# Performance work log

Measured on AMD Instinct MI355X. Metric: run time of the kernel, lower is better.

Reference implementation:

```python
"""Hybrid decoder trunk: DEPTH pre-norm residual layers, each with a parallel-head-group token mixer
(gated DeltaNet head group + LongNet-style dilated sliding-window attention head group with ALiBi)
followed by a gated MLP with a causal depthwise convolution, then a final RMSNorm.

Inputs:  x (BATCH, SEQ, D_MODEL) float32 plus per-layer parameters stacked on a leading DEPTH axis.
Output:  (BATCH, SEQ, D_MODEL).
"""
import math
import jax, jax.numpy as jnp
from jax import lax
import numpy as np

D_MODEL = 1024
BATCH = 8
SEQ = 4096
DEPTH = 2

GDN_HEADS = 4
GDN_HEAD_DIM = 128
GDN_WIDTH = GDN_HEADS * GDN_HEAD_DIM
CONV_WIDTH = 4
CHUNK = 64
SWA_HEADS = 8
SWA_HEAD_DIM = 64
SWA_WIDTH = SWA_HEADS * SWA_HEAD_DIM
DILATED_CONFIGS = ((128, 1), (512, 4), (2048, 16))
BAND_BLOCK = 128
MIX_WIDTH = GDN_WIDTH + SWA_WIDTH
IN_SIZES = (3 * GDN_WIDTH, GDN_WIDTH, GDN_HEADS, GDN_HEADS, SWA_WIDTH, SWA_WIDTH, SWA_WIDTH)
IN_COLS = sum(IN_SIZES)
IN_SPLITS = tuple(int(c) for c in np.cumsum(IN_SIZES)[:-1])
D_FF = 2816
FFN_CONV_WIDTH = 3
RMS_EPS = 1e-6
L2_EPS = 1e-6


def rmsnorm(x, gain):
    xf = x.astype(jnp.float32)
    y = xf * lax.rsqrt(jnp.mean(xf * xf, axis=-1, keepdims=True) + RMS_EPS)
    return (y * gain.astype(jnp.float32)).astype(x.dtype)


def l2norm(x):
    xf = x.astype(jnp.float32)
    return xf * lax.rsqrt(jnp.sum(xf * xf, axis=-1, keepdims=True) + L2_EPS)


def causal_dwconv(x, w):
    k_width = w.shape[0]
    s = x.shape[1]
    xp = jnp.pad(x, ((0, 0), (k_width - 1, 0), (0, 0)))
    return sum(xp[:, j:j + s] * w[j] for j in range(k_width))


def alibi_slopes(n_heads):
    return jnp.asarray(2.0 ** (-8.0 * np.arange(1, n_heads + 1) / n_heads), dtype=jnp.float32)


def chunk_gated_delta_rule(q, k, v, g, beta):
    '''S_t = a_t (I - b_t k_t k_t^T) S_{t-1} + b_t k_t v_t^T ;  o_t = S_t^T q_t  (chunked WY form).
    q, k: [B, H, S, Dk] (unit norm), v: [B, H, S, Dv], g: [B, H, S] log-decay, beta: [B, H, S].'''
    bn, h, s, dk = q.shape
    dv = v.shape[-1]
    n = s // CHUNK
    q = q * dk ** -0.5
    q = q.reshape(bn, h, n, CHUNK, dk)
    k = k.reshape(bn, h, n, CHUNK, dk)
    v = v.reshape(bn, h, n, CHUNK, dv)
    beta = beta.reshape(bn, h, n, CHUNK, 1)
    g = jnp.cumsum(g.reshape(bn, h, n, CHUNK), axis=-1)
    idx = jnp.arange(CHUNK)
    causal = idx[:, None] >= idx[None, :]
    strict = idx[:, None] > idx[None, :]
    decay = jnp.exp(jnp.where(causal, g[..., :, None] - g[..., None, :], -jnp.inf))
    k_beta = k * beta
    a = jnp.where(strict, jnp.einsum('bhnik,bhnjk->bhnij', k_beta, k) * decay, 0.0)
    rhs = jnp.concatenate([v * beta, k_beta * jnp.exp(g)[..., None]], axis=-1)
    sol = lax.linalg.triangular_solve(a, rhs, left_side=True, lower=True, unit_diagonal=True)
    u, w = sol[..., :dv], sol[..., dv:]
    a_qk = jnp.where(causal, jnp.einsum('bhnik,bhnjk->bhnij', q, k) * decay, 0.0)
    q_dec = q * jnp.exp(g)[..., None]
    g_last = g[..., -1:]
    k_dec = k * jnp.exp(g_last - g)[..., None]
    decay_last = jnp.exp(g_last[..., 0])

    def step(state, inp):
        qd, wc, uc, kd, aqk, dl = inp
        v_new = uc - jnp.einsum('bhik,bhkv->bhiv', wc, state)
        o = jnp.einsum('bhik,bhkv->bhiv', qd, state) + jnp.einsum('bhij,bhjv->bhiv', aqk, v_new)
        state = state * dl[..., None, None] + jnp.einsum('bhik,bhiv->bhkv', kd, v_new)
        return state, o

    xs = tuple(jnp.moveaxis(t, 2, 0) for t in (q_dec, w, u, k_dec, a_qk, decay_last))
    state0 = jnp.zeros((bn, h, dk, dv), jnp.float32)
    _, o = lax.scan(step, state0, xs)
    return jnp.moveaxis(o, 0, 2).reshape(bn, h, s, dv)


def gated_deltanet(qkv, z, b_logit, a_logit, conv_w, a_log, dt_bias, norm_gain):
    bn, s, _ = qkv.shape
    out_dtype = z.dtype
    qkv = jax.nn.silu(causal_dwconv(qkv, conv_w))
    q, k, v = jnp.split(qkv, 3, axis=-1)
    heads = lambda t: t.reshape(bn, s, GDN_HEADS, GDN_HEAD_DIM).transpose(0, 2, 1, 3)
    q = l2norm(heads(q))
    k = l2norm(heads(k))
    v = heads(v).astype(jnp.float32)
    beta = jax.nn.sigmoid(b_logit.astype(jnp.float32)).transpose(0, 2, 1)
    g = (-jnp.exp(a_log.astype(jnp.float32))
         * jax.nn.softplus(a_logit.astype(jnp.float32) + dt_bias.astype(jnp.float32))).transpose(0, 2, 1)
    o = chunk_gated_delta_rule(q, k, v, g, beta).transpose(0, 2, 1, 3)
    zf = z.reshape(bn, s, GDN_HEADS, GDN_HEAD_DIM).astype(jnp.float32)
    y = (o * lax.rsqrt(jnp.mean(o * o, axis=-1, keepdims=True) + RMS_EPS)
         * norm_gain.astype(jnp.float32) * jax.nn.silu(zf))
    return y.reshape(bn, s, GDN_WIDTH).astype(out_dtype)


def banded_causal_attention(q, k, v, n_back, step, slopes):
    '''Query l attends keys l - j, j = 0..n_back (n_back <= BAND_BLOCK), with ALiBi penalty on the
    true distance j*step. q, k, v: [N, H, L, Dh]. Returns output [N,H,L,Dh] and log-sum-exp [N,H,L].'''
    nb, h, l, dh = q.shape
    nblk = -(-l // BAND_BLOCK)
    lp = nblk * BAND_BLOCK
    qb = jnp.pad(q, ((0, 0), (0, 0), (0, lp - l), (0, 0))).reshape(nb, h, nblk, BAND_BLOCK, dh)

    def band(t):
        tp = jnp.pad(t, ((0, 0), (0, 0), (BAND_BLOCK, lp - l), (0, 0)))
        prev = tp[:, :, :lp].reshape(nb, h, nblk, BAND_BLOCK, dh)
        cur = tp[:, :, BAND_BLOCK:].reshape(nb, h, nblk, BAND_BLOCK, dh)
        return jnp.concatenate([prev, cur], axis=3)

    kb, vb = band(k), band(v)
    s = jnp.einsum('nhbqd,nhbkd->nhbqk', qb, kb).astype(jnp.float32) * dh ** -0.5
    qi = jnp.arange(BAND_BLOCK)[:, None]
    kj = jnp.arange(2 * BAND_BLOCK)[None, :]
    dist = qi + BAND_BLOCK - kj
    key_pos = (jnp.arange(nblk) * BAND_BLOCK - BAND_BLOCK)[:, None, None] + kj
    valid = (dist >= 0) & (dist <= n_back) & (key_pos >= 0)
    alibi = -slopes[:, None, None, None] * (dist * step).astype(jnp.float32)
    s = jnp.where(valid, s + alibi, -jnp.inf)
    m = jnp.max(s, axis=-1, keepdims=True)
    p = jnp.exp(s - m)
    den = jnp.sum(p, axis=-1, keepdims=True)
    o = jnp.einsum('nhbqk,nhbkd->nhbqd', p, vb.astype(jnp.float32)) / den
    lse = (m + jnp.log(den))[..., 0]
    return o.reshape(nb, h, lp, dh)[:, :, :l], lse.reshape(nb, h, lp)[:, :, :l]


def dilated_attention(q, k, v, slopes):
    bn, s, h, dh = q.shape
    outs, lses = [], []
    for window, dilation in DILATED_CONFIGS:
        l = s // dilation
        sub = lambda t: t.reshape(bn, l, dilation, h, dh).transpose(0, 2, 3, 1, 4).reshape(bn * dilation, h, l, dh)
        o, lse = banded_causal_attention(sub(q), sub(k), sub(v), window // dilation, dilation, slopes)
        outs.append(o.reshape(bn, dilation, h, l, dh).transpose(0, 3, 1, 2, 4).reshape(bn, s, h, dh))
        lses.append(lse.reshape(bn, dilation, h, l).transpose(0, 3, 1, 2).reshape(bn, s, h))
    weights = jax.nn.softmax(jnp.stack(lses), axis=0)
    return jnp.einsum('gbsh,gbshd->bshd', weights, jnp.stack(outs))


def setup_inputs(seed: int = 0) -> dict:
    key = jax.random.key(seed)
    ks = jax.random.split(key, 16)
    nrm = lambda kk, shape, fan_in: jax.random.normal(kk, shape, jnp.float32) * fan_in ** -0.5
    x = jax.random.normal(ks[0], (BATCH, SEQ, D_MODEL), jnp.float32)
    ln1 = 1.0 + 0.02 * jax.random.normal(ks[1], (DEPTH, D_MODEL), jnp.float32)
    w_in = nrm(ks[2], (DEPTH, D_MODEL, IN_COLS), D_MODEL)
    conv_qkv = nrm(ks[3], (DEPTH, CONV_WIDTH, 3 * GDN_WIDTH), CONV_WIDTH)
    a_log = jnp.log(jax.random.uniform(ks[4], (DEPTH, GDN_HEADS), jnp.float32, minval=1.0, maxval=16.0))
    dt = jnp.exp(jax.random.uniform(ks[5], (DEPTH, GDN_HEADS), jnp.float32,
                                    minval=math.log(1e-3), maxval=math.log(1e-1)))
    dt_bias = jnp.log(jnp.expm1(dt))
    gdn_norm = 1.0 + 0.02 * jax.random.normal(ks[6], (DEPTH, GDN_HEAD_DIM), jnp.float32)
    w_out = nrm(ks[7], (DEPTH, MIX_WIDTH, D_MODEL), MIX_WIDTH)
    ln2 = 1.0 + 0.02 * jax.random.normal(ks[8], (DEPTH, D_MODEL), jnp.float32)
    w_gate = nrm(ks[9], (DEPTH, D_MODEL, D_FF), D_MODEL)
    w_up = nrm(ks[10], (DEPTH, D_MODEL, D_FF), D_MODEL)
    ffn_conv = nrm(ks[11], (DEPTH, FFN_CONV_WIDTH, D_FF), FFN_CONV_WIDTH)
    w_down = nrm(ks[12], (DEPTH, D_FF, D_MODEL), D_FF)
    ln_f = 1.0 + 0.02 * jax.random.normal(ks[13], (D_MODEL,), jnp.float32)
    return {'x': x, 'ln1': ln1, 'w_in': w_in, 'conv_qkv': conv_qkv, 'a_log': a_log, 'dt_bias': dt_bias,
            'gdn_norm': gdn_norm, 'w_out': w_out, 'ln2': ln2, 'w_gate': w_gate, 'w_up': w_up,
            'ffn_conv': ffn_conv, 'w_down': w_down, 'ln_f': ln_f}


def reference(x, ln1, w_in, conv_qkv, a_log, dt_bias, gdn_norm, w_out, ln2, w_gate, w_up, ffn_conv, w_down, ln_f):
    bn, s, _ = x.shape
    slopes = alibi_slopes(SWA_HEADS)
    heads_b = lambda t: t.reshape(bn, s, SWA_HEADS, SWA_HEAD_DIM)
    for l in range(DEPTH):
        h = rmsnorm(x, ln1[l])
        proj = h @ w_in[l]
        qkv_a, z_a, b_a, a_a, q_b, k_b, v_b = jnp.split(proj, IN_SPLITS, axis=-1)
        y_a = gated_deltanet(qkv_a, z_a, b_a, a_a, conv_qkv[l], a_log[l], dt_bias[l], gdn_norm[l])
        y_b = dilated_attention(heads_b(q_b), heads_b(k_b), heads_b(v_b), slopes)
        y_b = y_b.reshape(bn, s, SWA_WIDTH).astype(x.dtype)
        x = x + jnp.concatenate([y_a, y_b], axis=-1) @ w_out[l]
        h = rmsnorm(x, ln2[l])
        gate = causal_dwconv(h @ w_gate[l], ffn_conv[l])
        x = x + (jax.nn.silu(gate) * (h @ w_up[l])) @ w_down[l]
    return rmsnorm(x, ln_f)
```

## Files before the change

kernel.hip:

```cpp
#include <hip/hip_runtime.h>
#include <hip/hip_cooperative_groups.h>
#include <cstdio>
#include <cstdint>
namespace cg = cooperative_groups;

namespace pg8 {
#define PG8_LAS __attribute__((address_space(3)))
typedef unsigned short bf16_t;
typedef short bf16x8 __attribute__((ext_vector_type(8)));
typedef float f32x4 __attribute__((ext_vector_type(4)));
typedef unsigned u32x4 __attribute__((ext_vector_type(4)));
constexpr int BM = 256, BK = 64, HALF = 128, HTB = HALF * BK * 2  , STAGE_BYTES = 8 * HTB, NXCD = 8;
#ifndef PG8_WGM
#define PG8_WGM 8
#endif
constexpr int WGM = PG8_WGM;

__host__ __device__ __forceinline__ int lds_byte(int r, int c) { const int st = (r >> 4) * 2 + (c >> 5), rr = r & 15, cc = c & 31, ob = rr * 64 + cc * 2; return st * 1024 + (ob ^ (((ob >> 9) & 1) << 5)); }
__host__ __device__ __forceinline__ void stage_rc(int b, int& R, int& C) { const int st = b / 1024, sb = b % 1024, swz = sb ^ (((sb >> 9) & 1) << 5); R = (st >> 1) * 16 + swz / 64; C = (st & 1) * 32 + (swz % 64) / 2; }
__host__ __device__ __forceinline__ int perm32(int rho) { const int n = rho >> 4, i = rho & 15; return 8 * (i >> 2) + 4 * n + (i & 3); }

typedef unsigned long long ssq_t;
__device__ __forceinline__ ssq_t ssq_pack(float s) { return (ssq_t)(s * 1048576.0f); }
__device__ __forceinline__ float ssq_val(ssq_t q) { return (float)(unsigned)(q >> 20) + (float)((unsigned)q & 0xfffffu) * (1.0f / 1048576.0f); }
struct Unit { int pm, pn; };
struct Gemm { const bf16_t* A; const bf16_t* Bt; int M, N, K; };

struct StaticOrder {
    int nM, nN, nwg, G, c;
    __host__ __device__ void init(int M, int N, int G_, int c_) { nM = M / BM; nN = N / BM; nwg = nM * nN; G = G_; c = c_; }
    __host__ __device__ bool next(int i, Unit& u) const {
        const long L = (long)i * G + c; if (L >= nwg) return false;
        int wgid = (int)L; { const int q = nwg / NXCD, r = nwg % NXCD, xcd = wgid % NXCD, off = wgid / NXCD; wgid = (xcd < r ? xcd * (q + 1) : r * (q + 1) + (xcd - r) * q) + off; }
        const int nig = WGM * nN, gid = wgid / nig, fm = gid * WGM, gsz = (nM - fm) < WGM ? (nM - fm) : WGM;
        u.pm = fm + ((wgid % nig) % gsz); u.pn = (wgid % nig) / gsz; return true;
    }
    __device__ __forceinline__ void a_ready(const Unit&) const {}
    __device__ __forceinline__ void done(const Unit&) const {}
};


typedef __bf16 bf16v2_t __attribute__((ext_vector_type(2)));
typedef float f32v2_t __attribute__((ext_vector_type(2)));
__device__ __forceinline__ unsigned cvt_pk_bf16(float lo, float hi) { const f32v2_t v = {lo, hi}; return __builtin_bit_cast(unsigned, __builtin_convertvector(v, bf16v2_t)); }
typedef unsigned u32x2 __attribute__((ext_vector_type(2)));
constexpr float RMS_EPS = 1e-6f;
constexpr int SIDE_OFF = 143360, SIDE_BYTES = 8192, SIDE_SSQ = 6144  ;

__device__ __forceinline__ float dpp_ror1(float v) { return __builtin_bit_cast(float, __builtin_amdgcn_update_dpp(0, __builtin_bit_cast(int, v), 0x121, 0xf, 0xf, false)); }
__device__ __forceinline__ float dpp_ror2(float v) { return __builtin_bit_cast(float, __builtin_amdgcn_update_dpp(0, __builtin_bit_cast(int, v), 0x122, 0xf, 0xf, false)); }
__device__ __forceinline__ f32x4 ror1v(f32x4 v) { return (f32x4){dpp_ror1(v[0]), dpp_ror1(v[1]), dpp_ror1(v[2]), dpp_ror1(v[3])}; }
__device__ __forceinline__ f32x4 ror2v(f32x4 v) { return (f32x4){dpp_ror2(v[0]), dpp_ror2(v[1]), dpp_ror2(v[2]), dpp_ror2(v[3])}; }
__device__ __forceinline__ float dpp_ror3(float v) { return __builtin_bit_cast(float, __builtin_amdgcn_update_dpp(0, __builtin_bit_cast(int, v), 0x123, 0xf, 0xf, false)); }
__device__ __forceinline__ f32x4 ror3v(f32x4 v) { return (f32x4){dpp_ror3(v[0]), dpp_ror3(v[1]), dpp_ror3(v[2]), dpp_ror3(v[3])}; }
template <int K> __device__ __forceinline__ float dpp_prev(float g, float gp) {
    const int o = __builtin_amdgcn_update_dpp(0, __builtin_bit_cast(int, gp), 0x120 + K, 0xf, 0xf, false);
    return __builtin_bit_cast(float, __builtin_amdgcn_update_dpp(o, __builtin_bit_cast(int, g), 0x110 + K, 0xf, 0xf, false));
}
template <int K> __device__ __forceinline__ f32x4 prevv(f32x4 g, f32x4 gp) { return (f32x4){dpp_prev<K>(g[0], gp[0]), dpp_prev<K>(g[1], gp[1]), dpp_prev<K>(g[2], gp[2]), dpp_prev<K>(g[3], gp[3])}; }
__device__ __forceinline__ float silu_f(float v) { return v * __builtin_amdgcn_rcpf(1.0f + __builtin_amdgcn_exp2f(-1.44269504089f * v)); }
struct EpiProj {
    static constexpr bool PERM = true, AFTER_DRAIN = false, IDEMPOTENT = false, TWICE = true;
#ifdef PROBE_EPI_TWICE
    __device__ __forceinline__ bool twice(const Unit& u) const { return (PROBE_EPI_TWICE == 1) ? (u.pn < split_pn) : (PROBE_EPI_TWICE == 2) ? (u.pn >= split_pn) : false; }
#endif
    bf16_t* O0; int ld0; bf16_t* O1; int ld1; int split_pn; const ssq_t* sumsq; const float* zgain; const PG8_LAS float* sidef;
    const float* cw  ; float* qfirst; float* qlast  ; PG8_LAS f32x4* xl  ;
    int skip;
    __device__ __forceinline__ void side(const Unit& u, PG8_LAS unsigned char* lds, int par, int wid, int lane_in) const {
        int lane = lane_in; asm volatile("" : "+v"(lane));
        if (wid == 0 || wid == 7) __builtin_amdgcn_global_load_lds((const unsigned*)(sumsq + u.pm * BM + (wid ? 128 : 0) + 2 * lane), (PG8_LAS unsigned*)(lds + SIDE_OFF + par * SIDE_BYTES + SIDE_SSQ + (wid ? 1024 : 0)), 16, 0, 0);
        if (wid == 1) __builtin_amdgcn_global_load_lds((const unsigned*)(zgain + 4 * (lane & 31)), (PG8_LAS unsigned*)(lds + SIDE_OFF + par * SIDE_BYTES + 1024), 16, 0, 0);
        if (wid >= 2 && wid < 6 && u.pn < split_pn) __builtin_amdgcn_global_load_lds((const unsigned*)(cw + (wid - 2) * 1536 + u.pn * BM + 4 * lane), (PG8_LAS unsigned*)(lds + SIDE_OFF + par * SIDE_BYTES + 2048 + (wid - 2) * 1024), 16, 0, 0);
    }
    __device__ __forceinline__ void operator()(f32x4 (&acc)[2][2][4][2], const Unit& u, int wr, int wc, int fr, int fq, int par, bool unit_scale = false) const {
        if (skip) {
#pragma unroll
            for (int ai = 0; ai < 2; ++ai)
#pragma unroll
                for (int bj = 0; bj < 2; ++bj)
#pragma unroll
                    for (int m = 0; m < 4; ++m) asm volatile("" :: "v"(acc[ai][bj][m][0]), "v"(acc[ai][bj][m][1]));
            return; }
        const int row0 = u.pm * BM + wr * 64 + fr; const PG8_LAS float* sf = sidef + par * (SIDE_BYTES / 4);
#pragma unroll
        for (int ai = 0; ai < 2; ++ai)
#pragma unroll
            for (int m = 0; m < 4; ++m) { float rs = __builtin_amdgcn_rsqf(ssq_val(*(const PG8_LAS ssq_t*)((const PG8_LAS unsigned char*)sf + SIDE_SSQ + 8 * (wr * 64 + fr + ai * HALF + m * 16))) * (1.0f / 1024.0f) + RMS_EPS); if (unit_scale) rs = 1.0f;
#pragma unroll
                for (int bj = 0; bj < 2; ++bj)
#pragma unroll
                    for (int n = 0; n < 2; ++n) acc[ai][bj][m][n] = acc[ai][bj][m][n] * rs; }
        if (u.pn < split_pn) {
            const int wid = wr * 4 + wc, colt = u.pn * BM + wc * 32 + 8 * fq;
            if (fr >= 13) {
#pragma unroll
                for (int ai = 0; ai < 2; ++ai)
#pragma unroll
                    for (int bj = 0; bj < 2; ++bj)
#pragma unroll
                        for (int n = 0; n < 2; ++n) xl[wid * 96 + (((ai * 2 + bj) * 2 + n) * 4 + fq) * 3 + (fr - 13)] = acc[ai][bj][3][n]; }
            if (wr == 0 && fr < 3) {
#pragma unroll
                for (int bj = 0; bj < 2; ++bj)
#pragma unroll
                    for (int n = 0; n < 2; ++n) *(f32x4*)(qfirst + ((size_t)u.pm * 3 + fr) * 1536 + colt + bj * HALF + 4 * n) = acc[0][bj][0][n]; }
            if (wr == 1 && fr >= 13) {
#pragma unroll
                for (int bj = 0; bj < 2; ++bj)
#pragma unroll
                    for (int n = 0; n < 2; ++n) *(f32x4*)(qlast + ((size_t)u.pm * 3 + (fr - 13)) * 1536 + colt + bj * HALF + 4 * n) = acc[1][bj][3][n]; }
            asm volatile("s_waitcnt lgkmcnt(0)" ::: "memory"); __builtin_amdgcn_s_barrier(); asm volatile("" ::: "memory");
#pragma unroll
            for (int bj = 0; bj < 2; ++bj) { const int cl = bj * HALF + wc * 32 + 8 * fq;
                f32x4 w0[2], w1[2], w2[2], w3[2];
#pragma unroll
                for (int n = 0; n < 2; ++n) { w0[n] = *(const PG8_LAS f32x4*)(sf + 512 + cl + 4 * n); w1[n] = *(const PG8_LAS f32x4*)(sf + 768 + cl + 4 * n); w2[n] = *(const PG8_LAS f32x4*)(sf + 1024 + cl + 4 * n); w3[n] = *(const PG8_LAS f32x4*)(sf + 1280 + cl + 4 * n); }
#pragma unroll
                for (int ai = 0; ai < 2; ++ai) {
                    const int swid = (wr == 1) ? wc : (4 + wc), sai = (wr == 1) ? ai : 0;
                    f32x4 prev[2];
#pragma unroll
                    for (int n = 0; n < 2; ++n) { prev[n] = (f32x4){0.f, 0.f, 0.f, 0.f};
                        if (fr >= 13 && (wr == 1 || ai == 1)) prev[n] = xl[swid * 96 + (((sai * 2 + bj) * 2 + n) * 4 + fq) * 3 + (fr - 13)]; }
#pragma unroll
                    for (int m = 0; m < 4; ++m) { u32x4 w;
#pragma unroll
                        for (int n = 0; n < 2; ++n) { const f32x4 g = acc[ai][bj][m][n], gp = (m == 0) ? prev[n] : acc[ai][bj][m - 1][n];
                            const f32x4 p1 = prevv<1>(g, gp), p2 = prevv<2>(g, gp), p3 = prevv<3>(g, gp);
                            const f32x4 cv = w0[n] * p3 + w1[n] * p2 + w2[n] * p1 + w3[n] * g;
                            if (n == 0) { w.x = cvt_pk_bf16(silu_f(cv[0]), silu_f(cv[1])); w.y = cvt_pk_bf16(silu_f(cv[2]), silu_f(cv[3])); }
                            else { w.z = cvt_pk_bf16(silu_f(cv[0]), silu_f(cv[1])); w.w = cvt_pk_bf16(silu_f(cv[2]), silu_f(cv[3])); } }
                        *(u32x4*)(O0 + (size_t)(row0 + ai * HALF + m * 16) * ld0 + colt + bj * HALF) = w; }
                } }
            return;
        }
        const int col0 = (u.pn - split_pn) * BM + wc * 32 + 8 * fq;
        const bool zt = (u.pn == split_pn) || (u.pn == split_pn + 1);
        f32x4 zg[2][2];
#pragma unroll
        for (int bj = 0; bj < 2; ++bj)
#pragma unroll
            for (int n = 0; n < 2; ++n) zg[bj][n] = *(const PG8_LAS f32x4*)(sf + 256 + ((col0 + bj * HALF + 4 * n) & 127));
#pragma unroll
        for (int ai = 0; ai < 2; ++ai)
#pragma unroll
            for (int m = 0; m < 4; ++m) { bf16_t* rowp = O1 + (size_t)(row0 + ai * HALF + m * 16) * ld1 + col0;
#pragma unroll
                for (int bj = 0; bj < 2; ++bj) { f32x4 v0 = acc[ai][bj][m][0], v1 = acc[ai][bj][m][1];
                    if (zt) { v0 = (f32x4){silu_f(v0[0]), silu_f(v0[1]), silu_f(v0[2]), silu_f(v0[3])} * zg[bj][0]; v1 = (f32x4){silu_f(v1[0]), silu_f(v1[1]), silu_f(v1[2]), silu_f(v1[3])} * zg[bj][1]; }
                    u32x4 w; w.x = cvt_pk_bf16(v0[0], v0[1]); w.y = cvt_pk_bf16(v0[2], v0[3]); w.z = cvt_pk_bf16(v1[0], v1[1]); w.w = cvt_pk_bf16(v1[2], v1[3]);
                    *(u32x4*)(rowp + bj * HALF) = w; } }
    }
};
struct EpiNull {
    static constexpr bool PERM = true, AFTER_DRAIN = false, IDEMPOTENT = true, TWICE = false;
    __device__ __forceinline__ void side(const Unit&, PG8_LAS unsigned char*, int, int, int) const {}
    __device__ __forceinline__ void operator()(f32x4 (&acc)[2][2][4][2], const Unit&, int, int, int, int, int) const {
#pragma unroll
        for (int ai = 0; ai < 2; ++ai)
#pragma unroll
            for (int bj = 0; bj < 2; ++bj)
#pragma unroll
                for (int m = 0; m < 4; ++m) { asm volatile("" :: "v"(acc[ai][bj][m][0]), "v"(acc[ai][bj][m][1])); }
    }
};
struct EpiResid {
    static constexpr bool PERM = true, AFTER_DRAIN = false, IDEMPOTENT = false, TWICE = false;
    bf16_t* xb; ssq_t* sumsq;
    __device__ __forceinline__ void side(const Unit&, PG8_LAS unsigned char*, int, int, int) const {}
    __device__ __forceinline__ void operator()(f32x4 (&acc)[2][2][4][2], const Unit& u, int wr, int wc, int fr, int fq, int par) const {
        const int row0 = u.pm * BM + wr * 64 + fr, col0 = u.pn * BM + wc * 32 + 8 * fq;
#pragma unroll
        for (int ai = 0; ai < 2; ++ai) {
            u32x4 r[4][2];
#pragma unroll
            for (int m = 0; m < 4; ++m)
#pragma unroll
                for (int bj = 0; bj < 2; ++bj) r[m][bj] = *(const u32x4*)(xb + (size_t)(row0 + ai * HALF + m * 16) * 1024 + col0 + bj * HALF);
            asm volatile("" ::: "memory");
#pragma unroll
            for (int m = 0; m < 4; ++m) { const int row = row0 + ai * HALF + m * 16; float ss = 0.f;
#pragma unroll
                for (int bj = 0; bj < 2; ++bj) { const u32x4 q = r[m][bj];
                    const f32x4 o0 = (f32x4){__builtin_bit_cast(float, q.x << 16), __builtin_bit_cast(float, q.x & 0xffff0000u), __builtin_bit_cast(float, q.y << 16), __builtin_bit_cast(float, q.y & 0xffff0000u)} + acc[ai][bj][m][0];
                    const f32x4 o1 = (f32x4){__builtin_bit_cast(float, q.z << 16), __builtin_bit_cast(float, q.z & 0xffff0000u), __builtin_bit_cast(float, q.w << 16), __builtin_bit_cast(float, q.w & 0xffff0000u)} + acc[ai][bj][m][1];
                    ss += ((o0[0] * o0[0] + o0[1] * o0[1]) + (o0[2] * o0[2] + o0[3] * o0[3])) + ((o1[0] * o1[0] + o1[1] * o1[1]) + (o1[2] * o1[2] + o1[3] * o1[3]));
                    u32x4 w; w.x = cvt_pk_bf16(o0[0], o0[1]); w.y = cvt_pk_bf16(o0[2], o0[3]); w.z = cvt_pk_bf16(o1[0], o1[1]); w.w = cvt_pk_bf16(o1[2], o1[3]);
                    *(u32x4*)(xb + (size_t)row * 1024 + col0 + bj * HALF) = w; }
                ss += __shfl_xor(ss, 16); ss += __shfl_xor(ss, 32);
                if (fq == 0) atomicAdd(sumsq + row, ssq_pack(ss)); }
        }
    }
};
struct EpiGateUp {
    static constexpr bool PERM = true, AFTER_DRAIN = false, IDEMPOTENT = false, TWICE = true;
#ifdef PROBE_EPI_TWICE
    __device__ __forceinline__ bool twice(const Unit& u) const { return PROBE_EPI_TWICE == 3; }
#endif
    bf16_t* act; const ssq_t* sumsq; const float* cw  ; float* hfirst; float* ufirst; float* hlast; PG8_LAS f32x4* xl  ; const PG8_LAS float* sidef;
    __device__ __forceinline__ void side(const Unit& u, PG8_LAS unsigned char* lds, int par, int wid, int lane_in) const {
        int lane = lane_in; asm volatile("" : "+v"(lane));
        if (wid == 0 || wid == 7) __builtin_amdgcn_global_load_lds((const unsigned*)(sumsq + u.pm * BM + (wid ? 128 : 0) + 2 * lane), (PG8_LAS unsigned*)(lds + SIDE_OFF + par * SIDE_BYTES + SIDE_SSQ + (wid ? 1024 : 0)), 16, 0, 0);
        if (wid == 1) __builtin_amdgcn_global_load_lds((const unsigned*)(cw + (lane >> 5) * 2816 + u.pn * 128 + 4 * (lane & 31)), (PG8_LAS unsigned*)(lds + SIDE_OFF + par * SIDE_BYTES + 1024), 16, 0, 0);
        if (wid == 2) __builtin_amdgcn_global_load_lds((const unsigned*)(cw + 2 * 2816 + u.pn * 128 + 4 * (lane & 31)), (PG8_LAS unsigned*)(lds + SIDE_OFF + par * SIDE_BYTES + 2048), 16, 0, 0);
    }
    __device__ __forceinline__ void operator()(f32x4 (&acc)[2][2][4][2], const Unit& u, int wr, int wc, int fr, int fq, int par, bool unit_scale = false) const {
        const int row0 = u.pm * BM + wr * 64 + fr, colf = u.pn * 128 + wc * 32 + 8 * fq;
        const int wid = wr * 4 + wc; const PG8_LAS float* sf = sidef + par * (SIDE_BYTES / 4);
#pragma unroll
        for (int ai = 0; ai < 2; ++ai)
#pragma unroll
            for (int m = 0; m < 4; ++m) { float rs = __builtin_amdgcn_rsqf(ssq_val(*(const PG8_LAS ssq_t*)((const PG8_LAS unsigned char*)sf + SIDE_SSQ + 8 * (wr * 64 + fr + ai * HALF + m * 16))) * (1.0f / 1024.0f) + RMS_EPS); if (unit_scale) rs = 1.0f;
#pragma unroll
                for (int bj = 0; bj < 2; ++bj)
#pragma unroll
                    for (int n = 0; n < 2; ++n) acc[ai][bj][m][n] = acc[ai][bj][m][n] * rs; }
        if (fr >= 14) {
#pragma unroll
            for (int ai = 0; ai < 2; ++ai)
#pragma unroll
                for (int n = 0; n < 2; ++n) xl[wid * 64 + ((ai * 2 + n) * 4 + fq) * 2 + (fr - 14)] = acc[ai][0][3][n];
        }
        if (wr == 0 && fr < 2) {
#pragma unroll
            for (int n = 0; n < 2; ++n) { *(f32x4*)(hfirst + ((size_t)u.pm * 2 + fr) * 2816 + colf + 4 * n) = acc[0][0][0][n]; *(f32x4*)(ufirst + ((size_t)u.pm * 2 + fr) * 2816 + colf + 4 * n) = acc[0][1][0][n]; }
        }
        if (wr == 1 && fr >= 14) {
#pragma unroll
            for (int n = 0; n < 2; ++n) *(f32x4*)(hlast + ((size_t)u.pm * 2 + (fr - 14)) * 2816 + colf + 4 * n) = acc[1][0][3][n];
        }
        asm volatile("s_waitcnt lgkmcnt(0)" ::: "memory"); __builtin_amdgcn_s_barrier(); asm volatile("" ::: "memory");
        f32x4 w0[2], w1[2], w2[2];
#pragma unroll
        for (int n = 0; n < 2; ++n) { const int cl = wc * 32 + 8 * fq + 4 * n; w0[n] = *(const PG8_LAS f32x4*)(sf + 256 + cl); w1[n] = *(const PG8_LAS f32x4*)(sf + 384 + cl); w2[n] = *(const PG8_LAS f32x4*)(sf + 512 + cl); }
#pragma unroll
        for (int ai = 0; ai < 2; ++ai) {
            f32x4 prev[2];
            const int swid = (wr == 1) ? wc : (4 + wc), sai = (wr == 1) ? ai : 0;
#pragma unroll
            for (int n = 0; n < 2; ++n) { prev[n] = (f32x4){0.f, 0.f, 0.f, 0.f};
                if (fr >= 14 && (wr == 1 || ai == 1)) prev[n] = xl[swid * 64 + ((sai * 2 + n) * 4 + fq) * 2 + (fr - 14)]; }
#pragma unroll
            for (int m = 0; m < 4; ++m) { bf16_t* rowp = act + (size_t)(row0 + ai * HALF + m * 16) * 2816 + colf; u32x4 w;
#pragma unroll
                for (int n = 0; n < 2; ++n) { const f32x4 g = acc[ai][0][m][n], gp = (m == 0) ? prev[n] : acc[ai][0][m - 1][n];
                    const f32x4 p1 = prevv<1>(g, gp), p2 = prevv<2>(g, gp);
                    const f32x4 cv = w0[n] * p2 + w1[n] * p1 + w2[n] * g, up = acc[ai][1][m][n];
                    const float r0 = silu_f(cv[0]) * up[0], r1 = silu_f(cv[1]) * up[1], r2 = silu_f(cv[2]) * up[2], r3 = silu_f(cv[3]) * up[3];
                    if (n == 0) { w.x = cvt_pk_bf16(r0, r1); w.y = cvt_pk_bf16(r2, r3); } else { w.z = cvt_pk_bf16(r0, r1); w.w = cvt_pk_bf16(r2, r3); } }
                *(u32x4*)rowp = w; }
        }
    }
};

template <class Epi, class Sched, bool ALIGN_EPI = false, bool SP2 = false>
__device__ __forceinline__ void gemm_phase(PG8_LAS unsigned char* lds, const Gemm g, const Sched& S, const Epi& E, int tid_in) {
    int tid_o = tid_in; asm volatile("" : "+v"(tid_o));
    const int tid = tid_o, wid = __builtin_amdgcn_readfirstlane(tid >> 6), lane = tid & 63, wr = wid >> 2, wc = wid & 3, fr = lane & 15, fq = lane >> 4;
    const int K = g.K, nt = K / BK;
    unsigned voffA[2], voffB[2];
#pragma unroll
    for (int i = 0; i < 2; ++i) { int R, C; stage_rc(tid * 16 + i * 8192, R, C); const int Rb = Epi::PERM ? ((R & ~31) + perm32(R & 31)) : R;
        voffA[i] = (unsigned)(R * K + C) * 2u; voffB[i] = (unsigned)(Rb * K + C) * 2u; }
    const size_t kstep = (size_t)(BK * 2);
    const size_t hstep = (size_t)HALF * K * 2;
    const size_t tstep = 2 * hstep;
    const unsigned ldsw = (unsigned)wid * 1024u;
    const int aoff = lds_byte(wr * 64 + fr, fq * 8), boff = lds_byte(wc * 32 + fr, fq * 8);
#define PG8_SA(b, h) (((b) * 2 + (h)) * HTB)
#define PG8_SB(b, h) ((4 + (b) * 2 + (h)) * HTB)
#define PG8_STAGE(bufoff, gbase, voff) do { _Pragma("unroll") for (int _i = 0; _i < 2; ++_i) \
        __builtin_amdgcn_global_load_lds((const unsigned*)((const char*)(gbase) + (voff)[_i]), (PG8_LAS unsigned*)(lds + (bufoff) + ldsw + _i * 8192), 16, 0, 0); } while (0)
#define PG8_LDA(dst, b, h) do { _Pragma("unroll") for (int m = 0; m < 4; ++m) _Pragma("unroll") for (int k = 0; k < 2; ++k) dst[m][k] = *(const PG8_LAS bf16x8*)(lds + PG8_SA(b, h) + aoff + m * 2048 + k * 1024); } while (0)
#define PG8_LDB(dst, b, h) do { _Pragma("unroll") for (int n = 0; n < 2; ++n) _Pragma("unroll") for (int k = 0; k < 2; ++k) dst[n][k] = *(const PG8_LAS bf16x8*)(lds + PG8_SB(b, h) + boff + n * 2048 + k * 1024); } while (0)
#define PG8_MMA(ai, bj, At, Bt) do { __builtin_amdgcn_s_setprio(1); _Pragma("unroll") for (int m = 0; m < 4; ++m) _Pragma("unroll") for (int n = 0; n < 2; ++n) _Pragma("unroll") for (int k = 0; k < 2; ++k) \
        acc[ai][bj][m][n] = __builtin_amdgcn_mfma_f32_16x16x32_bf16(Bt[n][k], At[m][k], acc[ai][bj][m][n], 0, 0, 0); __builtin_amdgcn_s_setprio(0); } while (0)
#define PG8_WAIT_V(n) asm volatile("s_waitcnt vmcnt(" #n ")" ::: "memory")
#define PG8_WAIT_L(n) asm volatile("s_waitcnt lgkmcnt(" #n ")" ::: "memory")
#define PG8_BAR __builtin_amdgcn_s_barrier()
#define PG8_SCHED __builtin_amdgcn_sched_barrier(0)
    Unit cur, nxt; int ui = 0;
    if (!S.next(0, cur)) return;
    f32x4 acc[2][2][4][2];
#pragma unroll
    for (int a = 0; a < 2; ++a)
#pragma unroll
        for (int b = 0; b < 2; ++b)
#pragma unroll
            for (int m = 0; m < 4; ++m)
#pragma unroll
                for (int n = 0; n < 2; ++n) acc[a][b][m][n] = (f32x4){0.f, 0.f, 0.f, 0.f};
    bf16x8 At[4][2], B0[2][2], B1[2][2];
    const char* cA = (const char*)g.A + (size_t)cur.pm * tstep; const char* cB = (const char*)g.Bt + (size_t)cur.pn * tstep;
    S.a_ready(cur);
    E.side(cur, lds, 0, wid, lane);
    if constexpr (SP2) {
        PG8_STAGE(PG8_SB(0, 0), cB, voffB); PG8_STAGE(PG8_SB(0, 1), cB + hstep, voffB); PG8_STAGE(PG8_SA(0, 0), cA, voffA); PG8_STAGE(PG8_SA(0, 1), cA + hstep, voffA);
        if (wr == 1) PG8_BAR;
        PG8_WAIT_V(2); PG8_BAR;
        PG8_STAGE(PG8_SB(1, 0), cB + kstep, voffB); PG8_STAGE(PG8_SA(1, 0), cA + kstep, voffA); PG8_STAGE(PG8_SB(1, 1), cB + hstep + kstep, voffB);
        PG8_WAIT_V(6); PG8_BAR;
    } else {
        PG8_STAGE(PG8_SB(0, 0), cB, voffB); PG8_STAGE(PG8_SA(0, 0), cA, voffA); PG8_STAGE(PG8_SB(0, 1), cB + hstep, voffB); PG8_STAGE(PG8_SA(0, 1), cA + hstep, voffA);
        if (wr == 1) PG8_BAR;
        PG8_WAIT_V(4); PG8_BAR;
        PG8_STAGE(PG8_SB(1, 0), cB + kstep, voffB); PG8_STAGE(PG8_SA(1, 0), cA + kstep, voffA); PG8_STAGE(PG8_SB(1, 1), cB + hstep + kstep, voffB);
        PG8_WAIT_V(6); PG8_BAR;
    }
    for (;;) {
        const bool has_next = S.next(ui + 1, nxt);
        const char* nA = has_next ? (const char*)g.A + (size_t)nxt.pm * tstep : cA; const char* nB = has_next ? (const char*)g.Bt + (size_t)nxt.pn * tstep : cB;
        for (int t = 0; t < nt; t += 2) {
            const bool last = (t == nt - 2);
            const char* a1 = cA + (size_t)(t + 1) * kstep;
            const char* a2 = last ? nA : cA + (size_t)(t + 2) * kstep; const char* b2 = last ? nB : cB + (size_t)(t + 2) * kstep;
            const char* a3 = a2 + kstep; const char* b3 = b2 + kstep;
            if (last && has_next) S.a_ready(nxt);
            if constexpr (SP2) {
            PG8_LDB(B0, 0, 0); PG8_LDB(B1, 0, 1); PG8_SCHED; PG8_LDA(At, 0, 0); PG8_STAGE(PG8_SA(1, 1), a1 + hstep, voffA);
            PG8_WAIT_V(8); PG8_WAIT_L(0); PG8_BAR; PG8_MMA(0, 0, At, B0); PG8_MMA(0, 1, At, B1); PG8_BAR; PG8_SCHED;
            PG8_LDA(At, 0, 1); PG8_STAGE(PG8_SB(0, 0), b2, voffB); PG8_STAGE(PG8_SB(0, 1), b2 + hstep, voffB); PG8_STAGE(PG8_SA(0, 0), a2, voffA);
            PG8_WAIT_V(8); PG8_WAIT_L(0); PG8_BAR; PG8_MMA(1, 0, At, B0); PG8_MMA(1, 1, At, B1); PG8_BAR; PG8_SCHED;
            PG8_LDB(B0, 1, 0); PG8_LDB(B1, 1, 1); PG8_SCHED; PG8_LDA(At, 1, 0); PG8_STAGE(PG8_SA(0, 1), a2 + hstep, voffA);
            PG8_WAIT_V(8); PG8_WAIT_L(0); PG8_BAR; PG8_MMA(0, 0, At, B0); PG8_MMA(0, 1, At, B1); PG8_BAR; PG8_SCHED;
            PG8_LDA(At, 1, 1); PG8_STAGE(PG8_SB(1, 0), b3, voffB); PG8_STAGE(PG8_SB(1, 1), b3 + hstep, voffB); PG8_STAGE(PG8_SA(1, 0), a3, voffA);
            PG8_WAIT_V(8); PG8_WAIT_L(0); PG8_BAR; PG8_MMA(1, 0, At, B0); PG8_MMA(1, 1, At, B1); PG8_BAR; PG8_SCHED;
            } else {
            PG8_LDB(B0, 0, 0); PG8_SCHED; PG8_LDA(At, 0, 0); PG8_STAGE(PG8_SA(1, 1), a1 + hstep, voffA);
            PG8_WAIT_L(8); PG8_BAR; PG8_WAIT_L(0); PG8_MMA(0, 0, At, B0); PG8_BAR; PG8_SCHED;
            PG8_LDB(B1, 0, 1); PG8_STAGE(PG8_SB(0, 0), b2, voffB);
            PG8_BAR; PG8_WAIT_L(0); PG8_MMA(0, 1, At, B1); PG8_BAR;
            PG8_LDA(At, 0, 1); PG8_STAGE(PG8_SA(0, 0), a2, voffA);
            PG8_BAR; PG8_WAIT_L(0); PG8_MMA(1, 0, At, B0); PG8_BAR; PG8_SCHED;
            PG8_STAGE(PG8_SB(0, 1), b2 + hstep, voffB);
            PG8_WAIT_V(6); PG8_BAR; PG8_MMA(1, 1, At, B1); PG8_BAR;
            PG8_LDB(B0, 1, 0); PG8_SCHED; PG8_LDA(At, 1, 0); PG8_STAGE(PG8_SA(0, 1), a2 + hstep, voffA);
            PG8_WAIT_L(8); PG8_BAR; PG8_WAIT_L(0); PG8_MMA(0, 0, At, B0); PG8_BAR; PG8_SCHED;
            PG8_LDB(B1, 1, 1); PG8_STAGE(PG8_SB(1, 0), b3, voffB);
            PG8_BAR; PG8_WAIT_L(0); PG8_MMA(0, 1, At, B1); PG8_BAR;
            PG8_LDA(At, 1, 1); PG8_STAGE(PG8_SA(1, 0), a3, voffA);
            PG8_BAR; PG8_WAIT_L(0); PG8_MMA(1, 0, At, B0); PG8_BAR; PG8_SCHED;
            PG8_STAGE(PG8_SB(1, 1), b3 + hstep, voffB);
            PG8_WAIT_V(6); PG8_BAR; PG8_MMA(1, 1, At, B1); PG8_BAR;
            }
        }
        if constexpr (ALIGN_EPI) { if (wr == 0) PG8_BAR; }
        if constexpr (!Epi::AFTER_DRAIN) { E(acc, cur, wr, wc, fr, fq, ui & 1);
#ifdef PROBE_EPI_TWICE
            if constexpr (Epi::TWICE) { if (E.twice(cur)) E(acc, cur, wr, wc, fr, fq, ui & 1, true); }
#endif
            S.done(cur); }
        if (!has_next) break;
#pragma unroll
        for (int a = 0; a < 2; ++a)
#pragma unroll
            for (int b = 0; b < 2; ++b)
#pragma unroll
                for (int m = 0; m < 4; ++m)
#pragma unroll
                    for (int n = 0; n < 2; ++n) acc[a][b][m][n] = (f32x4){0.f, 0.f, 0.f, 0.f};
        cur = nxt; cA = nA; cB = nB; ++ui;
        E.side(cur, lds, ui & 1, wid, lane);
        if constexpr (ALIGN_EPI) { if (wr == 1) PG8_BAR; }
    }
    PG8_WAIT_V(0);
    if constexpr (!ALIGN_EPI) { if (wr == 0) PG8_BAR; }
    PG8_BAR;
    if constexpr (Epi::AFTER_DRAIN) { E.fused(acc, cur, wr, wc, fr, fq, lds, wid, lane); S.done(cur); }
#undef PG8_SA
#undef PG8_SB
#undef PG8_STAGE
#undef PG8_LDA
#undef PG8_LDB
#undef PG8_MMA
#undef PG8_WAIT_V
#undef PG8_WAIT_L
#undef PG8_BAR
#undef PG8_SCHED
}
}
#ifndef PG8_SP2
#define PG8_SP2 true
#endif
#ifndef MK_SPLIT
#define MK_SPLIT 0
#endif

constexpr int NWAVES = 8, NTHREADS = 512;
constexpr int DM = 1024, SEQ = 4096, NB = 8, T = NB * SEQ, INC = 3592, NIN = 3584, DFF = 2816, NGU = 2 * DFF, DEPTH = 2;
constexpr int NPHASE = 2 + 6 * DEPTH;
constexpr size_t MiB = 1u << 20;
constexpr size_t WS_CTL = 0, CTL_ZERO_BYTES = 2 * MiB;
constexpr size_t WS_SUMSQ = 512 * 1024;
static_assert(WS_SUMSQ + 5 * (size_t)T * 8 <= CTL_ZERO_BYTES, "sumsq inside the zeroed region");
constexpr size_t WS_WLOG = 2 * MiB;
constexpr size_t WS_BG = 3 * MiB;
constexpr size_t WS_HFIRST = 4 * MiB, WS_UFIRST = 7 * MiB, WS_HLAST = 10 * MiB;
constexpr size_t WS_WIN = 16 * MiB, WS_WOUT = 30 * MiB, WS_WGU = 34 * MiB, WS_WD = 56 * MiB;
constexpr size_t WS_XB = 68 * MiB;
constexpr size_t WS_PA = 132 * MiB;
constexpr size_t WS_PREST = 228 * MiB;
constexpr size_t WS_ACT = 132 * MiB;
constexpr size_t WS_REC1 = 356 * MiB;
constexpr size_t WS_REC0 = 437 * MiB;
#define Y_BASE(F) ((unsigned char*)(F).out)
constexpr size_t WS_QFIRST = 501 * MiB, WS_QLAST = 504 * MiB;
constexpr size_t WS_END = 507 * MiB;
constexpr int REC_BYTES_C = 73728, REC0_N = 910;
static_assert((size_t)REC0_N * REC_BYTES_C <= 64 * MiB && (size_t)(2048 - REC0_N) * REC_BYTES_C <= 81 * MiB, "record regions");
constexpr int CW_BAR = 4096;
constexpr int RING_OFF = 0, RING_BYTES = 131072;
constexpr int XL_OFF = RING_BYTES;
constexpr int LDS_BYTES = 163840;
constexpr int LDSCTL_OFF = LDS_BYTES - 1024, MISC_OFF = LDSCTL_OFF + 320;

#define GAS __attribute__((address_space(1)))
// ... 926 lines not shown
```

Before: 2.291 ms.

## Permute A-tile rows so each lane owns consecutive rows in conv epilogues

Adds an A-row permutation (APERM) to the GEMM staging for the projection and gate/up epilogues, so that the four accumulator m-fragments of a lane map to four consecutive sequence rows instead of rows 16 apart. The causal depthwise convolution in the epilogue can then be computed mostly in-register from adjacent fragments, using one DPP row-shift per tap plus a small LDS exchange, instead of several cross-lane DPP ops per output. Halo bookkeeping (xl, first/last rows) is reworked to match, and the output row indexing changes accordingly. The cost is more complex indexing, a different global load access pattern for A, and correctness that depends on the permutation being applied consistently everywhere.

```diff
diff --git a/kernel.hip b/kernel.hip
--- a/kernel.hip
+++ b/kernel.hip
@@ -58,9 +58,11 @@
     return __builtin_bit_cast(float, __builtin_amdgcn_update_dpp(o, __builtin_bit_cast(int, g), 0x110 + K, 0xf, 0xf, false));
 }
 template <int K> __device__ __forceinline__ f32x4 prevv(f32x4 g, f32x4 gp) { return (f32x4){dpp_prev<K>(g[0], gp[0]), dpp_prev<K>(g[1], gp[1]), dpp_prev<K>(g[2], gp[2]), dpp_prev<K>(g[3], gp[3])}; }
+__device__ __forceinline__ float dpp_shr1(float g, float old) { return __builtin_bit_cast(float, __builtin_amdgcn_update_dpp(__builtin_bit_cast(int, old), __builtin_bit_cast(int, g), 0x111, 0xf, 0xf, false)); }
+__device__ __forceinline__ f32x4 shr1v(f32x4 g, f32x4 o) { return (f32x4){dpp_shr1(g[0], o[0]), dpp_shr1(g[1], o[1]), dpp_shr1(g[2], o[2]), dpp_shr1(g[3], o[3])}; }
 __device__ __forceinline__ float silu_f(float v) { return v * __builtin_amdgcn_rcpf(1.0f + __builtin_amdgcn_exp2f(-1.44269504089f * v)); }
 struct EpiProj {
-    static constexpr bool PERM = true, AFTER_DRAIN = false, IDEMPOTENT = false, TWICE = true;
+    static constexpr bool PERM = true, APERM = true, AFTER_DRAIN = false, IDEMPOTENT = false, TWICE = true;
 #ifdef PROBE_EPI_TWICE
     __device__ __forceinline__ bool twice(const Unit& u) const { return (PROBE_EPI_TWICE == 1) ? (u.pn < split_pn) : (PROBE_EPI_TWICE == 2) ? (u.pn >= split_pn) : false; }
 #endif
@@ -82,56 +84,63 @@
 #pragma unroll
                     for (int m = 0; m < 4; ++m) asm volatile("" :: "v"(acc[ai][bj][m][0]), "v"(acc[ai][bj][m][1]));
             return; }
-        const int row0 = u.pm * BM + wr * 64 + fr; const PG8_LAS float* sf = sidef + par * (SIDE_BYTES / 4);
-#pragma unroll
-        for (int ai = 0; ai < 2; ++ai)
-#pragma unroll
-            for (int m = 0; m < 4; ++m) { float rs = __builtin_amdgcn_rsqf(ssq_val(*(const PG8_LAS ssq_t*)((const PG8_LAS unsigned char*)sf + SIDE_SSQ + 8 * (wr * 64 + fr + ai * HALF + m * 16))) * (1.0f / 1024.0f) + RMS_EPS); if (unit_scale) rs = 1.0f;
+        const int rloc = wr * 64 + 4 * fr, row0 = u.pm * BM + rloc; const PG8_LAS float* sf = sidef + par * (SIDE_BYTES / 4);
+#pragma unroll
+        for (int ai = 0; ai < 2; ++ai) { const PG8_LAS ssq_t* sp = (const PG8_LAS ssq_t*)((const PG8_LAS unsigned char*)sf + SIDE_SSQ) + ai * HALF + rloc;
+#pragma unroll
+            for (int m = 0; m < 4; ++m) { float rs = __builtin_amdgcn_rsqf(ssq_val(sp[m]) * (1.0f / 1024.0f) + RMS_EPS); if (unit_scale) rs = 1.0f;
 #pragma unroll
                 for (int bj = 0; bj < 2; ++bj)
 #pragma unroll
-                    for (int n = 0; n < 2; ++n) acc[ai][bj][m][n] = acc[ai][bj][m][n] * rs; }
+                    for (int n = 0; n < 2; ++n) acc[ai][bj][m][n] = acc[ai][bj][m][n] * rs; } }
         if (u.pn < split_pn) {
             const int wid = wr * 4 + wc, colt = u.pn * BM + wc * 32 + 8 * fq;
-            if (fr >= 13) {
-#pragma unroll
-                for (int ai = 0; ai < 2; ++ai)
+            if (fr == 15) {
+#pragma unroll
+                for (int ai = 0; ai < 2; ++ai) if (wr == 0 || ai == 0) {
 #pragma unroll
                     for (int bj = 0; bj < 2; ++bj)
 #pragma unroll
-                        for (int n = 0; n < 2; ++n) xl[wid * 96 + (((ai * 2 + bj) * 2 + n) * 4 + fq) * 3 + (fr - 13)] = acc[ai][bj][3][n]; }
-            if (wr == 0 && fr < 3) {
+                        for (int n = 0; n < 2; ++n)
+#pragma unroll
+                            for (int jj = 0; jj < 3; ++jj) xl[wid * 96 + (((ai * 2 + bj) * 2 + n) * 4 + fq) * 3 + jj] = acc[ai][bj][jj + 1][n]; } }
+            if (wr == 0 && fr == 0) {
 #pragma unroll
                 for (int bj = 0; bj < 2; ++bj)
 #pragma unroll
-                    for (int n = 0; n < 2; ++n) *(f32x4*)(qfirst + ((size_t)u.pm * 3 + fr) * 1536 + colt + bj * HALF + 4 * n) = acc[0][bj][0][n]; }
-            if (wr == 1 && fr >= 13) {
+                    for (int n = 0; n < 2; ++n)
+#pragma unroll
+                        for (int m = 0; m < 3; ++m) *(f32x4*)(qfirst + ((size_t)u.pm * 3 + m) * 1536 + colt + bj * HALF + 4 * n) = acc[0][bj][m][n]; }
+            if (wr == 1 && fr == 15) {
 #pragma unroll
                 for (int bj = 0; bj < 2; ++bj)
 #pragma unroll
-                    for (int n = 0; n < 2; ++n) *(f32x4*)(qlast + ((size_t)u.pm * 3 + (fr - 13)) * 1536 + colt + bj * HALF + 4 * n) = acc[1][bj][3][n]; }
+                    for (int n = 0; n < 2; ++n)
+#pragma unroll
+                        for (int jj = 0; jj < 3; ++jj) *(f32x4*)(qlast + ((size_t)u.pm * 3 + jj) * 1536 + colt + bj * HALF + 4 * n) = acc[1][bj][jj + 1][n]; }
             asm volatile("s_waitcnt lgkmcnt(0)" ::: "memory"); __builtin_amdgcn_s_barrier(); asm volatile("" ::: "memory");
+            const int swid = (wr == 1) ? wc : (4 + wc);
 #pragma unroll
             for (int bj = 0; bj < 2; ++bj) { const int cl = bj * HALF + wc * 32 + 8 * fq;
                 f32x4 w0[2], w1[2], w2[2], w3[2];
 #pragma unroll
                 for (int n = 0; n < 2; ++n) { w0[n] = *(const PG8_LAS f32x4*)(sf + 512 + cl + 4 * n); w1[n] = *(const PG8_LAS f32x4*)(sf + 768 + cl + 4 * n); w2[n] = *(const PG8_LAS f32x4*)(sf + 1024 + cl + 4 * n); w3[n] = *(const PG8_LAS f32x4*)(sf + 1280 + cl + 4 * n); }
 #pragma unroll
-                for (int ai = 0; ai < 2; ++ai) {
-                    const int swid = (wr == 1) ? wc : (4 + wc), sai = (wr == 1) ? ai : 0;
-                    f32x4 prev[2];
-#pragma unroll
-                    for (int n = 0; n < 2; ++n) { prev[n] = (f32x4){0.f, 0.f, 0.f, 0.f};
-                        if (fr >= 13 && (wr == 1 || ai == 1)) prev[n] = xl[swid * 96 + (((sai * 2 + bj) * 2 + n) * 4 + fq) * 3 + (fr - 13)]; }
-#pragma unroll
-                    for (int m = 0; m < 4; ++m) { u32x4 w;
-#pragma unroll
-                        for (int n = 0; n < 2; ++n) { const f32x4 g = acc[ai][bj][m][n], gp = (m == 0) ? prev[n] : acc[ai][bj][m - 1][n];
-                            const f32x4 p1 = prevv<1>(g, gp), p2 = prevv<2>(g, gp), p3 = prevv<3>(g, gp);
-                            const f32x4 cv = w0[n] * p3 + w1[n] * p2 + w2[n] * p1 + w3[n] * g;
-                            if (n == 0) { w.x = cvt_pk_bf16(silu_f(cv[0]), silu_f(cv[1])); w.y = cvt_pk_bf16(silu_f(cv[2]), silu_f(cv[3])); }
-                            else { w.z = cvt_pk_bf16(silu_f(cv[0]), silu_f(cv[1])); w.w = cvt_pk_bf16(silu_f(cv[2]), silu_f(cv[3])); } }
-                        *(u32x4*)(O0 + (size_t)(row0 + ai * HALF + m * 16) * ld0 + colt + bj * HALF) = w; }
+                for (int ai = 0; ai < 2; ++ai) { const int sai = (wr == 1) ? ai : 0; u32x4 w[4];
+#pragma unroll
+                    for (int n = 0; n < 2; ++n) { f32x4 pv[3];
+#pragma unroll
+                        for (int jj = 0; jj < 3; ++jj) { pv[jj] = (f32x4){0.f, 0.f, 0.f, 0.f}; if (fr == 0 && (wr == 1 || ai == 1)) pv[jj] = xl[swid * 96 + (((sai * 2 + bj) * 2 + n) * 4 + fq) * 3 + jj]; }
+                        const f32x4 g0 = acc[ai][bj][0][n], g1 = acc[ai][bj][1][n], g2 = acc[ai][bj][2][n], g3 = acc[ai][bj][3][n];
+                        const f32x4 P1 = shr1v(g1, pv[0]), P2 = shr1v(g2, pv[1]), P3 = shr1v(g3, pv[2]);
+                        f32x4 o[4];
+                        o[0] = w0[n] * P1 + w1[n] * P2 + w2[n] * P3 + w3[n] * g0; o[1] = w0[n] * P2 + w1[n] * P3 + w2[n] * g0 + w3[n] * g1;
+                        o[2] = w0[n] * P3 + w1[n] * g0 + w2[n] * g1 + w3[n] * g2; o[3] = w0[n] * g0 + w1[n] * g1 + w2[n] * g2 + w3[n] * g3;
+#pragma unroll
+                        for (int m = 0; m < 4; ++m) { const unsigned a = cvt_pk_bf16(silu_f(o[m][0]), silu_f(o[m][1])), b = cvt_pk_bf16(silu_f(o[m][2]), silu_f(o[m][3]));
+                            if (n == 0) { w[m].x = a; w[m].y = b; } else { w[m].z = a; w[m].w = b; } } }
+#pragma unroll
+                    for (int m = 0; m < 4; ++m) *(u32x4*)(O0 + (size_t)(row0 + ai * HALF + m) * ld0 + colt + bj * HALF) = w[m];
                 } }
             return;
         }
@@ -145,7 +154,7 @@
 #pragma unroll
         for (int ai = 0; ai < 2; ++ai)
 #pragma unroll
-            for (int m = 0; m < 4; ++m) { bf16_t* rowp = O1 + (size_t)(row0 + ai * HALF + m * 16) * ld1 + col0;
+            for (int m = 0; m < 4; ++m) { bf16_t* rowp = O1 + (size_t)(row0 + ai * HALF + m) * ld1 + col0;
 #pragma unroll
                 for (int bj = 0; bj < 2; ++bj) { f32x4 v0 = acc[ai][bj][m][0], v1 = acc[ai][bj][m][1];
                     if (zt) { v0 = (f32x4){silu_f(v0[0]), silu_f(v0[1]), silu_f(v0[2]), silu_f(v0[3])} * zg[bj][0]; v1 = (f32x4){silu_f(v1[0]), silu_f(v1[1]), silu_f(v1[2]), silu_f(v1[3])} * zg[bj][1]; }
@@ -154,7 +163,7 @@
     }
 };
 struct EpiNull {
-    static constexpr bool PERM = true, AFTER_DRAIN = false, IDEMPOTENT = true, TWICE = false;
+    static constexpr bool PERM = true, APERM = false, AFTER_DRAIN = false, IDEMPOTENT = true, TWICE = false;
     __device__ __forceinline__ void side(const Unit&, PG8_LAS unsigned char*, int, int, int) const {}
     __device__ __forceinline__ void operator()(f32x4 (&acc)[2][2][4][2], const Unit&, int, int, int, int, int) const {
 #pragma unroll
@@ -166,7 +175,7 @@
     }
 };
 struct EpiResid {
-    static constexpr bool PERM = true, AFTER_DRAIN = false, IDEMPOTENT = false, TWICE = false;
+    static constexpr bool PERM = true, APERM = false, AFTER_DRAIN = false, IDEMPOTENT = false, TWICE = false;
     bf16_t* xb; ssq_t* sumsq;
     __device__ __forceinline__ void side(const Unit&, PG8_LAS unsigned char*, int, int, int) const {}
     __device__ __forceinline__ void operator()(f32x4 (&acc)[2][2][4][2], const Unit& u, int wr, int wc, int fr, int fq, int par) const {
@@ -194,7 +203,7 @@
     }
 };
 struct EpiGateUp {
-    static constexpr bool PERM = true, AFTER_DRAIN = false, IDEMPOTENT = false, TWICE = true;
+    static constexpr bool PERM = true, APERM = true, AFTER_DRAIN = false, IDEMPOTENT = false, TWICE = true;
 #ifdef PROBE_EPI_TWICE
     __device__ __forceinline__ bool twice(const Unit& u) const { return PROBE_EPI_TWICE == 3; }
 #endif
@@ -206,50 +215,57 @@
         if (wid == 2) __builtin_amdgcn_global_load_lds((const unsigned*)(cw + 2 * 2816 + u.pn * 128 + 4 * (lane & 31)), (PG8_LAS unsigned*)(lds + SIDE_OFF + par * SIDE_BYTES + 2048), 16, 0, 0);
     }
     __device__ __forceinline__ void operator()(f32x4 (&acc)[2][2][4][2], const Unit& u, int wr, int wc, int fr, int fq, int par, bool unit_scale = false) const {
-        const int row0 = u.pm * BM + wr * 64 + fr, colf = u.pn * 128 + wc * 32 + 8 * fq;
+        const int rloc = wr * 64 + 4 * fr, row0 = u.pm * BM + rloc, colf = u.pn * 128 + wc * 32 + 8 * fq;
         const int wid = wr * 4 + wc; const PG8_LAS float* sf = sidef + par * (SIDE_BYTES / 4);
 #pragma unroll
-        for (int ai = 0; ai < 2; ++ai)
-#pragma unroll
-            for (int m = 0; m < 4; ++m) { float rs = __builtin_amdgcn_rsqf(ssq_val(*(const PG8_LAS ssq_t*)((const PG8_LAS unsigned char*)sf + SIDE_SSQ + 8 * (wr * 64 + fr + ai * HALF + m * 16))) * (1.0f / 1024.0f) + RMS_EPS); if (unit_scale) rs = 1.0f;
+        for (int ai = 0; ai < 2; ++ai) { const PG8_LAS ssq_t* sp = (const PG8_LAS ssq_t*)((const PG8_LAS unsigned char*)sf + SIDE_SSQ) + ai * HALF + rloc;
+#pragma unroll
+            for (int m = 0; m < 4; ++m) { float rs = __builtin_amdgcn_rsqf(ssq_val(sp[m]) * (1.0f / 1024.0f) + RMS_EPS); if (unit_scale) rs = 1.0f;
 #pragma unroll
                 for (int bj = 0; bj < 2; ++bj)
 #pragma unroll
-                    for (int n = 0; n < 2; ++n) acc[ai][bj][m][n] = acc[ai][bj][m][n] * rs; }
-        if (fr >= 14) {
-#pragma unroll
-            for (int ai = 0; ai < 2; ++ai)
-#pragma unroll
-                for (int n = 0; n < 2; ++n) xl[wid * 64 + ((ai * 2 + n) * 4 + fq) * 2 + (fr - 14)] = acc[ai][0][3][n];
-        }
-        if (wr == 0 && fr < 2) {
-#pragma unroll
-            for (int n = 0; n < 2; ++n) { *(f32x4*)(hfirst + ((size_t)u.pm * 2 + fr) * 2816 + colf + 4 * n) = acc[0][0][0][n]; *(f32x4*)(ufirst + ((size_t)u.pm * 2 + fr) * 2816 + colf + 4 * n) = acc[0][1][0][n]; }
-        }
-        if (wr == 1 && fr >= 14) {
-#pragma unroll
-            for (int n = 0; n < 2; ++n) *(f32x4*)(hlast + ((size_t)u.pm * 2 + (fr - 14)) * 2816 + colf + 4 * n) = acc[1][0][3][n];
+                    for (int n = 0; n < 2; ++n) acc[ai][bj][m][n] = acc[ai][bj][m][n] * rs; } }
+        if (fr == 15) {
+#pragma unroll
+            for (int ai = 0; ai < 2; ++ai) if (wr == 0 || ai == 0) {
+#pragma unroll
+                for (int n = 0; n < 2; ++n)
+#pragma unroll
+                    for (int jj = 0; jj < 2; ++jj) xl[wid * 64 + ((ai * 2 + n) * 4 + fq) * 2 + jj] = acc[ai][0][jj + 2][n]; }
+        }
+        if (wr == 0 && fr == 0) {
+#pragma unroll
+            for (int n = 0; n < 2; ++n)
+#pragma unroll
+                for (int m = 0; m < 2; ++m) { *(f32x4*)(hfirst + ((size_t)u.pm * 2 + m) * 2816 + colf + 4 * n) = acc[0][0][m][n]; *(f32x4*)(ufirst + ((size_t)u.pm * 2 + m) * 2816 + colf + 4 * n) = acc[0][1][m][n]; }
+        }
+        if (wr == 1 && fr == 15) {
+#pragma unroll
+            for (int n = 0; n < 2; ++n)
+#pragma unroll
+                for (int jj = 0; jj < 2; ++jj) *(f32x4*)(hlast + ((size_t)u.pm * 2 + jj) * 2816 + colf + 4 * n) = acc[1][0][jj + 2][n];
         }
         asm volatile("s_waitcnt lgkmcnt(0)" ::: "memory"); __builtin_amdgcn_s_barrier(); asm volatile("" ::: "memory");
         f32x4 w0[2], w1[2], w2[2];
 #pragma unroll
         for (int n = 0; n < 2; ++n) { const int cl = wc * 32 + 8 * fq + 4 * n; w0[n] = *(const PG8_LAS f32x4*)(sf + 256 + cl); w1[n] = *(const PG8_LAS f32x4*)(sf + 384 + cl); w2[n] = *(const PG8_LAS f32x4*)(sf + 512 + cl); }
-#pragma unroll
-        for (int ai = 0; ai < 2; ++ai) {
-            f32x4 prev[2];
-            const int swid = (wr == 1) ? wc : (4 + wc), sai = (wr == 1) ? ai : 0;
-#pragma unroll
-            for (int n = 0; n < 2; ++n) { prev[n] = (f32x4){0.f, 0.f, 0.f, 0.f};
-                if (fr >= 14 && (wr == 1 || ai == 1)) prev[n] = xl[swid * 64 + ((sai * 2 + n) * 4 + fq) * 2 + (fr - 14)]; }
-#pragma unroll
-            for (int m = 0; m < 4; ++m) { bf16_t* rowp = act + (size_t)(row0 + ai * HALF + m * 16) * 2816 + colf; u32x4 w;
-#pragma unroll
-                for (int n = 0; n < 2; ++n) { const f32x4 g = acc[ai][0][m][n], gp = (m == 0) ? prev[n] : acc[ai][0][m - 1][n];
-                    const f32x4 p1 = prevv<1>(g, gp), p2 = prevv<2>(g, gp);
-                    const f32x4 cv = w0[n] * p2 + w1[n] * p1 + w2[n] * g, up = acc[ai][1][m][n];
-                    const float r0 = silu_f(cv[0]) * up[0], r1 = silu_f(cv[1]) * up[1], r2 = silu_f(cv[2]) * up[2], r3 = silu_f(cv[3]) * up[3];
-                    if (n == 0) { w.x = cvt_pk_bf16(r0, r1); w.y = cvt_pk_bf16(r2, r3); } else { w.z = cvt_pk_bf16(r0, r1); w.w = cvt_pk_bf16(r2, r3); } }
-                *(u32x4*)rowp = w; }
+        const int swid = (wr == 1) ? wc : (4 + wc);
+#pragma unroll
+        for (int ai = 0; ai < 2; ++ai) { const int sai = (wr == 1) ? ai : 0; u32x4 w[4];
+#pragma unroll
+            for (int n = 0; n < 2; ++n) { f32x4 pv[2];
+#pragma unroll
+                for (int jj = 0; jj < 2; ++jj) { pv[jj] = (f32x4){0.f, 0.f, 0.f, 0.f}; if (fr == 0 && (wr == 1 || ai == 1)) pv[jj] = xl[swid * 64 + ((sai * 2 + n) * 4 + fq) * 2 + jj]; }
+                const f32x4 g0 = acc[ai][0][0][n], g1 = acc[ai][0][1][n], g2 = acc[ai][0][2][n], g3 = acc[ai][0][3][n];
+                const f32x4 P2 = shr1v(g2, pv[0]), P3 = shr1v(g3, pv[1]);
+                f32x4 o[4];
+                o[0] = w0[n] * P2 + w1[n] * P3 + w2[n] * g0; o[1] = w0[n] * P3 + w1[n] * g0 + w2[n] * g1; o[2] = w0[n] * g0 + w1[n] * g1 + w2[n] * g2; o[3] = w0[n] * g1 + w1[n] * g2 + w2[n] * g3;
+#pragma unroll
+                for (int m = 0; m < 4; ++m) { const f32x4 up = acc[ai][1][m][n];
+                    const unsigned a = cvt_pk_bf16(silu_f(o[m][0]) * up[0], silu_f(o[m][1]) * up[1]), b = cvt_pk_bf16(silu_f(o[m][2]) * up[2], silu_f(o[m][3]) * up[3]);
+                    if (n == 0) { w[m].x = a; w[m].y = b; } else { w[m].z = a; w[m].w = b; } } }
+#pragma unroll
+            for (int m = 0; m < 4; ++m) *(u32x4*)(act + (size_t)(row0 + ai * HALF + m) * 2816 + colf) = w[m];
         }
     }
 };
@@ -262,7 +278,8 @@
     unsigned voffA[2], voffB[2];
 #pragma unroll
     for (int i = 0; i < 2; ++i) { int R, C; stage_rc(tid * 16 + i * 8192, R, C); const int Rb = Epi::PERM ? ((R & ~31) + perm32(R & 31)) : R;
-        voffA[i] = (unsigned)(R * K + C) * 2u; voffB[i] = (unsigned)(Rb * K + C) * 2u; }
+        const int Ra = Epi::APERM ? ((R & ~63) + 4 * (R & 15) + ((R >> 4) & 3)) : R;
+        voffA[i] = (unsigned)(Ra * K + C) * 2u; voffB[i] = (unsigned)(Rb * K + C) * 2u; }
     const size_t kstep = (size_t)(BK * 2);
     const size_t hstep = (size_t)HALF * K * 2;
     const size_t tstep = 2 * hstep;
```

Result: no change. 2.261 ms (-1.3%).
